# Kernel tuning notes

Measured on AMD Instinct MI355X. Metric: run time of the kernel, lower is better.

Reference implementation:

```python
"""Hybrid chunk-causal streaming encoder trunk (2 layers), Hymba-style parallel head groups.

Each layer: RMSNorm -> ONE combined input projection whose columns are partitioned among
three token-mixer head groups (GLA linear attention / Conformer convolution module /
chunked relative-bias attention) -> outputs concatenated -> ONE output projection ->
residual add; then RMSNorm -> squared-ReLU MLP -> residual add. Final RMSNorm.

Inputs:  x (BATCH, SEQ, D_MODEL) float32 plus per-layer parameters stacked on a leading
         DEPTH axis.
Output:  (BATCH, SEQ, D_MODEL).
All mixers are chunk-causal with CHUNK = 64 frames.
"""
import jax, jax.numpy as jnp
from jax import lax
import numpy as np

D_MODEL = 1024
BATCH = 8
SEQ = 4096
DEPTH = 2

CHUNK = 64
D_MIX = D_MODEL

GLA_DV = 96
GLA_DK = 48
GLA_WIDTH = 3 * D_MODEL // 8
GLA_HEADS = GLA_WIDTH // GLA_DV
GLA_KEY_WIDTH = GLA_HEADS * GLA_DK
GLA_GATE_RANK = 16
GLA_GATE_TAU = 16.0

CONV_WIDTH = D_MODEL // 4
CONV_KERNEL = 31

ATT_HEAD_DIM = 64
ATT_WIDTH = 3 * D_MODEL // 8
ATT_HEADS = ATT_WIDTH // ATT_HEAD_DIM
ATT_LEFT_CHUNKS = 8
ATT_BAND_CHUNKS = ATT_LEFT_CHUNKS + 1
ATT_BAND = ATT_BAND_CHUNKS * CHUNK
MAX_REL_DIST = 128
N_REL = 2 * MAX_REL_DIST + 1

D_FF = 4 * D_MODEL

EPS = 1e-6
NEG_INF = -1e30

IN_SIZES = (
    GLA_KEY_WIDTH,
    GLA_KEY_WIDTH,
    GLA_WIDTH,
    GLA_WIDTH,
    GLA_GATE_RANK,
    2 * CONV_WIDTH,
    ATT_WIDTH,
    ATT_WIDTH,
    ATT_WIDTH,
)
D_IN = int(sum(IN_SIZES))
IN_SPLITS = [int(s) for s in np.cumsum(IN_SIZES)[:-1]]


def rmsnorm(x, g):
    xf = x.astype(jnp.float32)
    y = xf * lax.rsqrt(jnp.mean(xf * xf, axis=-1, keepdims=True) + EPS)
    return (y * g.astype(jnp.float32)).astype(x.dtype)


def gla_mixer(q, k, v, g, gate_lr, w_gate, b_gate, out_norm):
    """Chunk-causal GLA: S_t = diag(alpha_t) S_{t-1} + k_t v_t^T; frame t reads the
    state at the end of its own chunk, o_t = q_t S_end(chunk(t))."""
    dtype = v.dtype
    B, S = q.shape[:2]
    nc = S // CHUNK
    f32 = jnp.float32
    shp_k = (B, nc, CHUNK, GLA_HEADS, GLA_DK)
    qf = q.astype(f32).reshape(shp_k) * (GLA_DK ** -0.5)
    kf = k.astype(f32).reshape(shp_k)
    vf = v.astype(f32).reshape(B, nc, CHUNK, GLA_HEADS, GLA_DV)
    z = gate_lr.astype(f32) @ w_gate.astype(f32) + b_gate.astype(f32)
    log_a = (jax.nn.log_sigmoid(z) / GLA_GATE_TAU).reshape(shp_k)
    cum = jnp.cumsum(log_a, axis=2)
    end = cum[:, :, -1:]
    k_dec = kf * jnp.exp(end - cum)
    chunk_decay = jnp.exp(end[:, :, 0])
    kv = jnp.einsum('bnchk,bnchv->bnhkv', k_dec, vf)

    def step(state, inp):
        a, kv_c = inp
        state = a[..., None] * state + kv_c
        return state, state

    init = jnp.zeros((B, GLA_HEADS, GLA_DK, GLA_DV), f32)
    _, states = lax.scan(step, init, (jnp.moveaxis(chunk_decay, 1, 0), jnp.moveaxis(kv, 1, 0)))
    o = jnp.einsum('bnchk,nbhkv->bnchv', qf, states)
    o = o.reshape(B, S, GLA_HEADS, GLA_DV)
    o = o * lax.rsqrt(jnp.mean(o * o, axis=-1, keepdims=True) + EPS)
    o = o.reshape(B, S, GLA_WIDTH) * out_norm.astype(f32)
    o = o * jax.nn.silu(g.astype(f32))
    return o.astype(dtype)


def conv_mixer(u, w_dw, b_dw, ln_g, ln_b):
    """Conformer conv module: GLU -> causal depthwise conv(31) -> LayerNorm -> swish.
    (its final pointwise projection is the conv block of the shared output projection)"""
    dtype = u.dtype
    a, b = jnp.split(u, 2, axis=-1)
    h = a * jax.nn.sigmoid(b)
    h = lax.conv_general_dilated(
        h, w_dw.reshape(CONV_KERNEL, 1, CONV_WIDTH).astype(h.dtype),
        window_strides=(1,), padding=((CONV_KERNEL - 1, 0),),
        dimension_numbers=('NWC', 'WIO', 'NWC'), feature_group_count=CONV_WIDTH)
    hf = h.astype(jnp.float32) + b_dw.astype(jnp.float32)
    mu = jnp.mean(hf, axis=-1, keepdims=True)
    var = jnp.mean(jnp.square(hf - mu), axis=-1, keepdims=True)
    hf = (hf - mu) * lax.rsqrt(var + EPS) * ln_g.astype(jnp.float32) + ln_b.astype(jnp.float32)
    return jax.nn.silu(hf).astype(dtype)


def chunk_attention(q, k, v, rel_bias):
    """Each chunk's queries attend to own chunk + previous 8 chunks (9-chunk key band),
    with a learned per-head bias indexed by clipped relative distance."""
    dtype = v.dtype
    B, S = q.shape[:2]
    nc = S // CHUNK
    shp = (B, nc, CHUNK, ATT_HEADS, ATT_HEAD_DIM)
    qc, kc, vc = q.reshape(shp), k.reshape(shp), v.reshape(shp)
    pad = ((0, 0), (ATT_LEFT_CHUNKS, 0), (0, 0), (0, 0), (0, 0))
    kp, vp = jnp.pad(kc, pad), jnp.pad(vc, pad)
    k_band = jnp.concatenate([kp[:, w:w + nc] for w in range(ATT_BAND_CHUNKS)], axis=2)
    v_band = jnp.concatenate([vp[:, w:w + nc] for w in range(ATT_BAND_CHUNKS)], axis=2)
    scores = jnp.einsum('bnqhd,bnkhd->bnhqk', qc, k_band).astype(jnp.float32) * (ATT_HEAD_DIM ** -0.5)
    q_pos = np.arange(CHUNK)[:, None]
    k_pos = np.arange(ATT_BAND)[None, :] - ATT_LEFT_CHUNKS * CHUNK
    rel_idx = np.clip(q_pos - k_pos, -MAX_REL_DIST, MAX_REL_DIST) + MAX_REL_DIST
    bias = rel_bias.astype(jnp.float32)[:, rel_idx]
    key_chunk = np.arange(nc)[:, None] - ATT_LEFT_CHUNKS + np.repeat(np.arange(ATT_BAND_CHUNKS), CHUNK)[None, :]
    valid = key_chunk >= 0
    scores = jnp.where(valid[None, :, None, None, :], scores + bias[None, None], NEG_INF)
    p = jax.nn.softmax(scores, axis=-1).astype(dtype)
    o = jnp.einsum('bnhqk,bnkhd->bnqhd', p, v_band)
    return o.reshape(B, S, ATT_WIDTH)


def sq_relu_mlp(x, w_up, w_down):
    h = jax.nn.relu(x @ w_up)
    return (h * h) @ w_down


def setup_inputs(seed: int = 0) -> dict:
    key = jax.random.key(seed)
    ks = jax.random.split(key, 20)
    f32 = jnp.float32
    nrm = lambda k, shape, s: (jax.random.normal(k, shape, f32) * s)
    return {
        "x": nrm(ks[0], (BATCH, SEQ, D_MODEL), 1.0),
        "norm_mix": 1.0 + nrm(ks[1], (DEPTH, D_MODEL), 0.01),
        "w_in": nrm(ks[2], (DEPTH, D_MODEL, D_IN), D_MODEL ** -0.5),
        "w_gla_gate": nrm(ks[3], (DEPTH, GLA_GATE_RANK, GLA_KEY_WIDTH), GLA_GATE_RANK ** -0.5),
        "b_gla_gate": nrm(ks[4], (DEPTH, GLA_KEY_WIDTH), 0.1),
        "gla_norm": 1.0 + nrm(ks[5], (DEPTH, GLA_WIDTH), 0.01),
        "w_dw": nrm(ks[6], (DEPTH, CONV_KERNEL, CONV_WIDTH), CONV_KERNEL ** -0.5),
        "b_dw": nrm(ks[7], (DEPTH, CONV_WIDTH), 0.01),
        "conv_ln_g": 1.0 + nrm(ks[8], (DEPTH, CONV_WIDTH), 0.01),
        "conv_ln_b": nrm(ks[9], (DEPTH, CONV_WIDTH), 0.01),
        "rel_bias": nrm(ks[10], (DEPTH, ATT_HEADS, N_REL), 0.1),
        "w_out": nrm(ks[11], (DEPTH, D_MIX, D_MODEL), D_MIX ** -0.5),
        "norm_ffn": 1.0 + nrm(ks[12], (DEPTH, D_MODEL), 0.01),
        "w_up": nrm(ks[13], (DEPTH, D_MODEL, D_FF), D_MODEL ** -0.5),
        "w_down": nrm(ks[14], (DEPTH, D_FF, D_MODEL), D_FF ** -0.5),
        "norm_final": 1.0 + nrm(ks[15], (D_MODEL,), 0.01),
    }


def reference(x, norm_mix, w_in, w_gla_gate, b_gla_gate, gla_norm, w_dw, b_dw,
              conv_ln_g, conv_ln_b, rel_bias, w_out, norm_ffn, w_up, w_down, norm_final):
    h = x
    for l in range(DEPTH):
        xn = rmsnorm(h, norm_mix[l])
        proj = xn @ w_in[l]
        (g_q, g_k, g_v, g_g, g_lr, c_u, a_q, a_k, a_v) = jnp.split(proj, IN_SPLITS, axis=-1)
        o_gla = gla_mixer(g_q, g_k, g_v, g_g, g_lr, w_gla_gate[l], b_gla_gate[l], gla_norm[l])
        o_conv = conv_mixer(c_u, w_dw[l], b_dw[l], conv_ln_g[l], conv_ln_b[l])
        o_att = chunk_attention(a_q, a_k, a_v, rel_bias[l])
        mixed = jnp.concatenate([o_gla, o_conv, o_att], axis=-1)
        h = h + mixed @ w_out[l]
        h = h + sq_relu_mlp(rmsnorm(h, norm_ffn[l]), w_up[l], w_down[l])
    return rmsnorm(h, norm_final)
```

## Files before the change

kernel.hip:

```cpp
#include <hip/hip_runtime.h>
#include <hip/hip_cooperative_groups.h>
#include <cstdio>
#include <cstdint>
namespace cg = cooperative_groups;
#ifndef USE_XCD
#define USE_XCD 1
#endif
#ifndef PROBE_DRY
#define PROBE_DRY 0
#endif
#ifndef WSTAG
#define WSTAG 1
#endif
#ifndef ATT_BLOCK
#define ATT_BLOCK 1
#endif
namespace pg8 {
#define PG8_LAS __attribute__((address_space(3)))
typedef unsigned short bf16_t;
typedef short bf16x8 __attribute__((ext_vector_type(8)));
typedef float f32x4 __attribute__((ext_vector_type(4)));
typedef unsigned u32x4 __attribute__((ext_vector_type(4)));
constexpr int BM = 256, BK = 64, HALF = 128, HTB = HALF * BK * 2  , STAGE_BYTES = 8 * HTB, NXCD = 8, WGM = 8;

__host__ __device__ __forceinline__ int lds_byte(int r, int c) { const int st = (r >> 4) * 2 + (c >> 5), rr = r & 15, cc = c & 31, ob = rr * 64 + cc * 2; return st * 1024 + (ob ^ (((ob >> 9) & 1) << 5)); }
__host__ __device__ __forceinline__ void stage_rc(int b, int& R, int& C) { const int st = b / 1024, sb = b % 1024, swz = sb ^ (((sb >> 9) & 1) << 5); R = (st >> 1) * 16 + swz / 64; C = (st & 1) * 32 + (swz % 64) / 2; }
__host__ __device__ __forceinline__ int perm32(int rho) { const int n = rho >> 4, i = rho & 15; return 8 * (i >> 2) + 4 * n + (i & 3); }

struct Unit { int pm, pn; };
struct Gemm { const bf16_t* A; const bf16_t* Bt; int M, N, K; };

struct StaticOrder {
    int nM, nN, nwg, G, c;
    __host__ __device__ void init(int M, int N, int G_, int c_) { nM = M / BM; nN = N / BM; nwg = nM * nN; G = G_; c = c_; }
    __host__ __device__ bool next(int i, Unit& u) const {
        const long L = (long)i * G + c; if (L >= nwg) return false;
        int wgid = (int)L; { const int q = nwg / NXCD, r = nwg % NXCD, xcd = wgid % NXCD, off = wgid / NXCD; wgid = (xcd < r ? xcd * (q + 1) : r * (q + 1) + (xcd - r) * q) + off; }
        const int nig = WGM * nN, gid = wgid / nig, fm = gid * WGM, gsz = (nM - fm) < WGM ? (nM - fm) : WGM;
        u.pm = fm + ((wgid % nig) % gsz); u.pn = (wgid % nig) / gsz; return true;
    }
    __device__ __forceinline__ void a_ready(const Unit&) const {}
    __device__ __forceinline__ void done(const Unit&) const {}
};

__device__ __forceinline__ unsigned cvt_pk_bf16(float lo, float hi) { unsigned r; asm volatile("v_cvt_pk_bf16_f32 %0, %1, %2" : "=v"(r) : "v"(lo), "v"(hi)); return r; }

__device__ __forceinline__ unsigned cvtpk2(float lo, float hi) { typedef float f2_t __attribute__((ext_vector_type(2))); typedef __bf16 b2_t __attribute__((ext_vector_type(2))); f2_t v = {lo, hi}; b2_t b = __builtin_convertvector(v, b2_t); return __builtin_bit_cast(unsigned, b); }
__device__ __forceinline__ float row_rstd16(const float* sspart, int row, int fq) {
    const f32x4 p = *(const f32x4*)(sspart + (size_t)row * 16 + 4 * fq);
    float s = (p[0] + p[1]) + (p[2] + p[3]);
    s += __shfl_xor(s, 16); s += __shfl_xor(s, 32);
    return __builtin_amdgcn_rsqf(s * (1.0f / 1024.0f) + 1e-6f);
}
template <int ACT, bool DRY = false> struct EpiScaleBf16 {
    static constexpr bool PERM = true, AFTER_DRAIN = false;
    bf16_t* O; int ldc; const float* sspart;
    __device__ __forceinline__ void operator()(const f32x4 (&acc)[2][2][4][2], const Unit& u, int wr, int wc, int fr, int fq) const {
        const int row0 = u.pm * BM + wr * 64 + fr; const int col0 = u.pn * BM + wc * 32 + 8 * fq;
        float rs[2][4];
#pragma unroll
        for (int ai = 0; ai < 2; ++ai)
#pragma unroll
            for (int m = 0; m < 4; ++m) { const f32x4 p = *(const f32x4*)(sspart + (size_t)(row0 + ai * HALF + m * 16) * 16 + 4 * fq); rs[ai][m] = (p[0] + p[1]) + (p[2] + p[3]); }
#pragma unroll
        for (int ai = 0; ai < 2; ++ai)
#pragma unroll
            for (int m = 0; m < 4; ++m) { float s = rs[ai][m]; s += __shfl_xor(s, 16); s += __shfl_xor(s, 32); rs[ai][m] = __builtin_amdgcn_rsqf(s * (1.0f / 1024.0f) + 1e-6f); }
#pragma unroll
        for (int ai = 0; ai < 2; ++ai)
#pragma unroll
            for (int m = 0; m < 4; ++m) { const int row = row0 + ai * HALF + m * 16; const float r = rs[ai][m];
                bf16_t* rowp = O + (size_t)row * ldc + col0;
#pragma unroll
                for (int bj = 0; bj < 2; ++bj) { f32x4 v0 = acc[ai][bj][m][0] * r, v1 = acc[ai][bj][m][1] * r;
                    if (ACT == 1) {
#pragma unroll
                        for (int e = 0; e < 4; ++e) { const float a = fmaxf(v0[e], 0.f), b = fmaxf(v1[e], 0.f); v0[e] = a * a; v1[e] = b * b; } }
                    u32x4 w; w.x = cvtpk2(v0[0], v0[1]); w.y = cvtpk2(v0[2], v0[3]); w.z = cvtpk2(v1[0], v1[1]); w.w = cvtpk2(v1[2], v1[3]);
                    if (!DRY || w.x == 0x7fc17fc1u) *(u32x4*)(rowp + bj * HALF) = w; } }
    }
};
struct EpiResid {
    static constexpr bool PERM = false, AFTER_DRAIN = false;
    bf16_t* hb; float* sspart;
    __device__ __forceinline__ void operator()(const f32x4 (&acc)[2][2][4][2], const Unit& u, int wr, int wc, int fr, int fq) const {
        typedef unsigned u32x2v __attribute__((ext_vector_type(2)));
        const int col0 = u.pn * BM + wc * 32 + 4 * fq;
#pragma unroll
        for (int ai = 0; ai < 2; ++ai) {
            u32x2v bs[4][2][2];
#pragma unroll
            for (int m = 0; m < 4; ++m) { const size_t off = (size_t)(u.pm * BM + ai * HALF + wr * 64 + m * 16 + fr) * 1024 + col0;
#pragma unroll
                for (int bj = 0; bj < 2; ++bj)
#pragma unroll
                    for (int n = 0; n < 2; ++n) bs[m][bj][n] = *(const u32x2v*)(hb + off + bj * HALF + n * 16); }
            asm volatile("" ::: "memory");
#pragma unroll
            for (int m = 0; m < 4; ++m) { const int r = u.pm * BM + ai * HALF + wr * 64 + m * 16 + fr; const size_t off = (size_t)r * 1024 + col0; float ss = 0.f;
#pragma unroll
                for (int bj = 0; bj < 2; ++bj)
#pragma unroll
                    for (int n = 0; n < 2; ++n) { const u32x2v b = bs[m][bj][n]; f32x4 o = acc[ai][bj][m][n];
                        o[0] += __uint_as_float(b.x << 16); o[1] += __uint_as_float(b.x & 0xffff0000u); o[2] += __uint_as_float(b.y << 16); o[3] += __uint_as_float(b.y & 0xffff0000u);
                        u32x2v w; w.x = cvtpk2(o[0], o[1]); w.y = cvtpk2(o[2], o[3]); *(u32x2v*)(hb + off + bj * HALF + n * 16) = w;
                        ss += (o[0] * o[0] + o[1] * o[1]) + (o[2] * o[2] + o[3] * o[3]); }
                ss += __shfl_xor(ss, 16); ss += __shfl_xor(ss, 32);
                if (fq == 0) sspart[(size_t)r * 16 + u.pn * 4 + wc] = ss; }
            asm volatile("" ::: "memory");
        }
    }
};
template <class Epi, class Sched, bool ALIGN_EPI = false, bool SP2 = false>
__device__ __forceinline__ void gemm_phase(PG8_LAS unsigned char* lds, const Gemm g, const Sched& S, const Epi& E) {
    int tid_ = threadIdx.x; asm volatile("" : "+v"(tid_));
    const int tid = tid_, wid = __builtin_amdgcn_readfirstlane(tid >> 6), lane = tid & 63, wr = wid >> 2, wc = wid & 3, fr = lane & 15, fq = lane >> 4;
    const int K = g.K, nt = K / BK;
    unsigned voffA[2], voffB[2];
#pragma unroll
    for (int i = 0; i < 2; ++i) { int R, C; stage_rc(tid * 16 + i * 8192, R, C); const int Rb = Epi::PERM ? ((R & ~31) + perm32(R & 31)) : R;
        voffA[i] = (unsigned)(R * K + C) * 2u; voffB[i] = (unsigned)(Rb * K + C) * 2u; }
    const size_t kstep = (size_t)(BK * 2);
    const size_t hstep = (size_t)HALF * K * 2;
    const size_t tstep = 2 * hstep;
    const unsigned ldsw = (unsigned)wid * 1024u;
    const int aoff = lds_byte(wr * 64 + fr, fq * 8), boff = lds_byte(wc * 32 + fr, fq * 8);
#define PG8_SA(b, h) (((b) * 2 + (h)) * HTB)
#define PG8_SB(b, h) ((4 + (b) * 2 + (h)) * HTB)
#define PG8_STAGE(bufoff, gbase, voff) do { _Pragma("unroll") for (int _i = 0; _i < 2; ++_i) \
        __builtin_amdgcn_global_load_lds((const unsigned*)((const char*)(gbase) + (voff)[_i]), (PG8_LAS unsigned*)(lds + (bufoff) + ldsw + _i * 8192), 16, 0, 0); } while (0)
#define PG8_LDA(dst, b, h) do { _Pragma("unroll") for (int m = 0; m < 4; ++m) _Pragma("unroll") for (int k = 0; k < 2; ++k) dst[m][k] = *(const PG8_LAS bf16x8*)(lds + PG8_SA(b, h) + aoff + m * 2048 + k * 1024); } while (0)
#define PG8_LDB(dst, b, h) do { _Pragma("unroll") for (int n = 0; n < 2; ++n) _Pragma("unroll") for (int k = 0; k < 2; ++k) dst[n][k] = *(const PG8_LAS bf16x8*)(lds + PG8_SB(b, h) + boff + n * 2048 + k * 1024); } while (0)
#define PG8_MMA(ai, bj, At, Bt) do { __builtin_amdgcn_s_setprio(1); _Pragma("unroll") for (int m = 0; m < 4; ++m) _Pragma("unroll") for (int n = 0; n < 2; ++n) _Pragma("unroll") for (int k = 0; k < 2; ++k) \
        acc[ai][bj][m][n] = __builtin_amdgcn_mfma_f32_16x16x32_bf16(Bt[n][k], At[m][k], acc[ai][bj][m][n], 0, 0, 0); __builtin_amdgcn_s_setprio(0); } while (0)
#define PG8_WAIT_V(n) asm volatile("s_waitcnt vmcnt(" #n ")" ::: "memory")
#define PG8_WAIT_L(n) asm volatile("s_waitcnt lgkmcnt(" #n ")" ::: "memory")
#define PG8_BAR __builtin_amdgcn_s_barrier()
#define PG8_SCHED __builtin_amdgcn_sched_barrier(0)
    Unit cur, nxt; int ui = 0;
    if (!S.next(0, cur)) return;
    f32x4 acc[2][2][4][2];
#pragma unroll
    for (int a = 0; a < 2; ++a)
#pragma unroll
        for (int b = 0; b < 2; ++b)
#pragma unroll
            for (int m = 0; m < 4; ++m)
#pragma unroll
                for (int n = 0; n < 2; ++n) acc[a][b][m][n] = (f32x4){0.f, 0.f, 0.f, 0.f};
    bf16x8 At[4][2], B0[2][2], B1[2][2];
// ... 138 lines not shown
        u32x4 o; o.x = cvtpk(s[0 * 33], s[1 * 33]); o.y = cvtpk(s[2 * 33], s[3 * 33]); o.z = cvtpk(s[4 * 33], s[5 * 33]); o.w = cvtpk(s[6 * 33], s[7 * 33]);
        *(u32x4*)(WT + (size_t)(dst_row0 + n) * K + k0 + 8 * c) = o; }
    LDS_FENCE();
}
__device__ __forceinline__ void p0_copy_item(const float* W, int ldw, int src0, const float* gain, LAS float* scr, int k0, int lane) {
#pragma unroll
    for (int i = 0; i < 32; ++i) { const int kk = 2 * i + (lane >> 5); const float g = gain ? gain[k0 + kk] : 1.f;
        scr[kk * 33 + (lane & 31)] = W[(size_t)(k0 + kk) * ldw + src0 + (lane & 31)] * g; }
}
__device__ __forceinline__ void p0_weights(CArgs* ka, LAS float* scr, int lo, int hi, int gw, int ngw, int lane) {
    constexpr int I_IN = 16 * 96, I_OUT = 16 * 32, I_UP = 16 * 128, I_DN = 64 * 32, I_L = I_IN + I_OUT + I_UP + I_DN;
    unsigned char* ws = ka->ws;
    for (int it = lo + gw; it < hi; it += ngw) {
        const int l = it / I_L; int r = it - l * I_L;
        unsigned char* wl = ws + WS_W + (size_t)l * W_LAYER;
        if (r < I_IN) {
            const int kb = r / 96, nb = r % 96, k0 = 64 * kb, n0 = 32 * nb;
            const float* W = ka->in[2] + (size_t)l * DM * DIN_SRC; const float* gain = ka->in[1] + l * DM;
            if (n0 < GZ) p0_copy_item(W, DIN_SRC, n0, gain, scr, k0, lane);
            else if (n0 < CU) {
                const float* wg = ka->in[3] + (size_t)l * 16 * 192; const int j = n0 - GZ + (lane & 31);
                float wgc[16];
#pragma unroll
                for (int q = 0; q < 16; ++q) wgc[q] = wg[q * 192 + j];
#pragma unroll 4
                for (int i = 0; i < 32; ++i) { const int kk = 2 * i + (lane >> 5); const f32x4* wr = (const f32x4*)(W + (size_t)(k0 + kk) * DIN_SRC + 1152); float s = 0.f;
#pragma unroll
                    for (int q = 0; q < 4; ++q) { const f32x4 wv = wr[q]; s += (wv[0] * wgc[4 * q] + wv[1] * wgc[4 * q + 1]) + (wv[2] * wgc[4 * q + 2] + wv[3] * wgc[4 * q + 3]); }
                    scr[kk * 33 + (lane & 31)] = s * gain[k0 + kk]; }
            }
            else if (n0 < PEND) p0_copy_item(W, DIN_SRC, n0 - CU + 1168, gain, scr, k0, lane);
            else {
#pragma unroll 8
                for (int i = 0; i < 32; ++i) scr[(2 * i + (lane >> 5)) * 33 + (lane & 31)] = 0.f;
            }
            p0_store_tile(scr, (bf16*)(wl + W_IN), DM, n0, k0, lane);
            continue;
        }
        r -= I_IN;
        if (r < I_OUT) { const int kb = r / 32, nb = r % 32; p0_copy_item(ka->in[11] + (size_t)l * DM * DM, DM, 32 * nb, kb < 6 ? ka->in[5] + l * 384 : nullptr, scr, 64 * kb, lane);     p0_store_tile(scr, (bf16*)(wl + W_OUT), DM, 32 * nb, 64 * kb, lane); continue; }
        r -= I_OUT;
        if (r < I_UP) { const int kb = r / 128, nb = r % 128; p0_copy_item(ka->in[13] + (size_t)l * DM * FF, FF, 32 * nb, ka->in[12] + l * DM, scr, 64 * kb, lane); p0_store_tile(scr, (bf16*)(wl + W_UP), DM, 32 * nb, 64 * kb, lane); continue; }
        r -= I_UP;
        { const int kb = r / 32, nb = r % 32; p0_copy_item(ka->in[14] + (size_t)l * FF * DM, DM, 32 * nb, nullptr, scr, 64 * kb, lane); p0_store_tile(scr, (bf16*)(wl + W_DN), FF, 32 * nb, 64 * kb, lane); }
    }
}
__device__ __forceinline__ void p0_rows(const float* x, bf16* hb, float* sspart, int gw, int ngw, int lane) {
    for (int m0 = gw; m0 < MTOK; m0 += 4 * ngw) {
        f32x4 v[4][4];
#pragma unroll
        for (int q = 0; q < 4; ++q) { int m = m0 + q * ngw; m = m < MTOK ? m : m0; const f32x4* xr = (const f32x4*)(x + (size_t)m * DM) + lane;
#pragma unroll
            for (int j = 0; j < 4; ++j) v[q][j] = xr[64 * j]; }
#pragma unroll
        for (int q = 0; q < 4; ++q) { const int m = m0 + q * ngw; if (m < MTOK) {
            float s = 0.f;
#pragma unroll
            for (int j = 0; j < 4; ++j) s += (v[q][j][0] * v[q][j][0] + v[q][j][1] * v[q][j][1]) + (v[q][j][2] * v[q][j][2] + v[q][j][3] * v[q][j][3]);
            s = wave_sum(s);
            u32x2* o = (u32x2*)(hb + (size_t)m * DM) + lane;
#pragma unroll
            for (int j = 0; j < 4; ++j) { u32x2 w; w.x = cvtpk(v[q][j][0], v[q][j][1]); w.y = cvtpk(v[q][j][2], v[q][j][3]); o[64 * j] = w; }
            if (lane < 16) sspart[(size_t)m * 16 + lane] = s * (1.0f / 16.0f); } }
    }
}
__device__ __forceinline__ void final_rows(float* out, const bf16* hb, const float* sspart, const float* g, int gw, int ngw, int lane) {
    f32x4 gv[4];
#pragma unroll
    for (int j = 0; j < 4; ++j) gv[j] = ((const f32x4*)g)[lane + 64 * j];
    for (int m0 = gw; m0 < MTOK; m0 += 4 * ngw) {
        u32x2 v[4][4]; float ps[4];
#pragma unroll
        for (int q = 0; q < 4; ++q) { int m = m0 + q * ngw; m = m < MTOK ? m : m0; const u32x2* xr = (const u32x2*)(hb + (size_t)m * DM) + lane;
            ps[q] = lane < 16 ? sspart[(size_t)m * 16 + lane] : 0.f;
#pragma unroll
            for (int j = 0; j < 4; ++j) v[q][j] = xr[64 * j]; }
#pragma unroll
        for (int q = 0; q < 4; ++q) { const int m = m0 + q * ngw; if (m < MTOK) {
            const float rs = __builtin_amdgcn_rsqf(wave_sum(ps[q]) * (1.0f / 1024.0f) + EPS);
            f32x4* xr = (f32x4*)(out + (size_t)m * DM) + lane;
#pragma unroll
            for (int j = 0; j < 4; ++j) { f32x4 o; o[0] = bflo(v[q][j].x); o[1] = bfhi(v[q][j].x); o[2] = bflo(v[q][j].y); o[3] = bfhi(v[q][j].y); xr[64 * j] = o * rs * gv[j]; } } }
    }
}

__device__ __forceinline__ void conv_item(const bf16* proj, const float* wdw, const float* bdw, const float* lng, const float* lnb, bf16* mixed, LAS unsigned char* lds, int bc, int tid, int wave, int lane) {
    asm volatile("" : "+v"(lane), "+v"(tid));
    const int c = bc & 63; const size_t tokb = (size_t)(bc >> 6) * SEQ; const int t0 = c * 64;
    LAS float* gl = (LAS float*)lds;
    const int c4 = lane * 4;
    f32x4 wr[31];
#pragma unroll
    for (int j = 0; j < 31; ++j) wr[j] = *(const f32x4*)(wdw + j * 256 + c4);
    const f32x4 bias = *(const f32x4*)(bdw + c4);
    const f32x4 g = *(const f32x4*)(lng + c4), be = *(const f32x4*)(lnb + c4);
    {
        u32x2 av[12], gv[12];
#pragma unroll
        for (int ii = 0; ii < 12; ++ii) { const int idx = tid + ii * 512, row = idx >> 6, c4 = (idx & 63) * 4; int t = t0 - 30 + row; t = t < 0 ? 0 : (row > 93 ? t0 : t);
            const bf16* p = proj + (tokb + t) * LDP + CU + c4; av[ii] = *(const u32x2*)p; gv[ii] = *(const u32x2*)(p + 256); }
#pragma unroll
        for (int ii = 0; ii < 12; ++ii) { const int idx = tid + ii * 512, row = idx >> 6, c4 = (idx & 63) * 4, t = t0 - 30 + row;
            const u32x2 a = av[ii], g = gv[ii];
            const float a0 = bflo(a.x), a1 = bfhi(a.x), a2 = bflo(a.y), a3 = bfhi(a.y), g0 = bflo(g.x), g1 = bfhi(g.x), g2 = bflo(g.y), g3 = bfhi(g.y);
            f32x4 v; v[0] = a0 / (1.f + __expf(-g0)); v[1] = a1 / (1.f + __expf(-g1)); v[2] = a2 / (1.f + __expf(-g2)); v[3] = a3 / (1.f + __expf(-g3));
            if (t < 0) v = (f32x4){0.f, 0.f, 0.f, 0.f};
            if (row < 94) *(LAS f32x4*)(gl + row * 256 + c4) = v; }
    }
    __syncthreads();
#pragma nounroll
    for (int tq = 0; tq < 2; ++tq) {
        f32x4 acc[4];
#pragma unroll
        for (int to = 0; to < 4; ++to) acc[to] = bias;
        const LAS float* gp = gl + (8 * wave + 4 * tq) * 256 + c4;
#pragma unroll
        for (int rin = 0; rin < 34; ++rin) { const f32x4 x = *(const LAS f32x4*)(gp + rin * 256);
#pragma unroll
            for (int to = 0; to < 4; ++to) { const int j = rin - to; if (j >= 0 && j <= 30) acc[to] += wr[j] * x; }
            if ((rin & 7) == 7) asm volatile("" ::: "memory"); }
#pragma unroll
        for (int to = 0; to < 4; ++to) {
            const f32x4 a = acc[to]; const float mean = wave_sum((a[0] + a[1]) + (a[2] + a[3])) * (1.0f / 256.0f);
            const f32x4 d = a - mean; const float var = wave_sum((d[0] * d[0] + d[1] * d[1]) + (d[2] * d[2] + d[3] * d[3])) * (1.0f / 256.0f);
            const float rs = __builtin_amdgcn_rsqf(var + EPS);
            f32x4 y = d * rs * g + be;
#pragma unroll
            for (int e = 0; e < 4; ++e) y[e] = y[e] / (1.f + __expf(-y[e]));
            u32x2 w; w.x = cvtpk(y[0], y[1]); w.y = cvtpk(y[2], y[3]);
            *(u32x2*)(mixed + (tokb + t0 + 8 * wave + 4 * tq + to) * DM + MIX_CONV + c4) = w;
        }
    }
    __syncthreads();
}

#define GLDS16(gp, lp) __builtin_amdgcn_global_load_lds((const unsigned*)(gp), (LAS unsigned*)(lp), 16, 0, 0)
__device__ __forceinline__ void attn_unit(const bf16* proj, bf16* mixed, const LAS float* biasT, LAS unsigned char* vimg, int u, int lane) {
    asm volatile("" : "+v"(lane));
    const int half = u & 1; int t = u >> 1; const int h = t % 6; t /= 6; const int c = t & 63;
    const int r32 = lane & 31, hi = lane >> 5;
    const size_t tok0 = (size_t)t * 64;
    const int iq = 32 * half + r32;
    const bf16* qp = proj + (tok0 + iq) * LDP + AQ + h * 64 + 8 * hi;
    bf16x8 qf[4];
#pragma unroll
    for (int ks = 0; ks < 4; ++ks) qf[ks] = *(const bf16x8*)(qp + 16 * ks);
    float mrun = -1e30f, lrun = 0.f; f32x16 o0, o1;
#pragma unroll
    for (int r = 0; r < 16; ++r) { o0[r] = 0.f; o1[r] = 0.f; }
    const LAS float* bh = biasT + h * 260;
    const unsigned trb = ((lane >> 4) & 1) * 32 + (lane & 3) * 8 + (4 * hi + ((lane & 15) >> 2)) * 64;
    const float C2 = 0.125f * LOG2E;
    const int w0 = (c < 8 ? 8 - c : 0);
// ... 54 lines not shown
            u32x4 a, b;
            a.x = cvtpk(s0[8 * s2 + 0], s0[8 * s2 + 1]); a.y = cvtpk(s0[8 * s2 + 2], s0[8 * s2 + 3]); a.z = cvtpk(s0[8 * s2 + 4], s0[8 * s2 + 5]); a.w = cvtpk(s0[8 * s2 + 6], s0[8 * s2 + 7]);
            b.x = cvtpk(s1[8 * s2 + 0], s1[8 * s2 + 1]); b.y = cvtpk(s1[8 * s2 + 2], s1[8 * s2 + 3]); b.z = cvtpk(s1[8 * s2 + 4], s1[8 * s2 + 5]); b.w = cvtpk(s1[8 * s2 + 6], s1[8 * s2 + 7]);
            pf[0][s2] = __builtin_bit_cast(bf16x8, a); pf[1][s2] = __builtin_bit_cast(bf16x8, b);
        }
        asm volatile("s_waitcnt vmcnt(16)" ::: "memory");
        const LAS unsigned char* vc = vimg + buf * 8192;
#pragma unroll
        for (int kb = 0; kb < 2; ++kb)
#pragma unroll
            for (int s2 = 0; s2 < 2; ++s2) {
                const unsigned off = (4 * kb + 2 * s2) * 512 + trb;
                const bf16x8 v0 = cat8(trrd(vc + off), trrd(vc + off + 512));
                const bf16x8 v1 = cat8(trrd(vc + 4096 + off), trrd(vc + 4096 + off + 512));
                o0 = MFMA32(v0, pf[kb][s2], o0); o1 = MFMA32(v1, pf[kb][s2], o1);
            }
#pragma unroll
        for (int kb = 0; kb < 2; ++kb)
#pragma unroll
            for (int ks = 0; ks < 4; ++ks) kf[kb][ks] = kn[kb][ks];
        buf ^= 1;
    }
    lrun += __shfl_xor(lrun, 32);
    const float inv = 1.0f / lrun;
    bf16* op = mixed + (tok0 + iq) * DM + MIX_ATT + h * 64 + 4 * hi;
#pragma unroll
    for (int rg = 0; rg < 4; ++rg) {
        u32x2 w0v, w1v;
        w0v.x = cvtpk(o0[4 * rg] * inv, o0[4 * rg + 1] * inv); w0v.y = cvtpk(o0[4 * rg + 2] * inv, o0[4 * rg + 3] * inv);
        w1v.x = cvtpk(o1[4 * rg] * inv, o1[4 * rg + 1] * inv); w1v.y = cvtpk(o1[4 * rg + 2] * inv, o1[4 * rg + 3] * inv);
        *(u32x2*)(op + 8 * rg) = w0v; *(u32x2*)(op + 32 + 8 * rg) = w1v;
    }
    asm volatile("s_waitcnt vmcnt(0) lgkmcnt(0)" ::: "memory");
}

__device__ __forceinline__ void attn_block_unit(const bf16* proj, bf16* mixed, const LAS float* biasT, LAS unsigned char* ring, int u, int wave, int lane) {
    asm volatile("" : "+v"(lane));
    const int h = u % 6; const int bg = u / 6; const int g = bg & 15, b = bg >> 4;
    const int qc = wave >> 1, half = wave & 1;
    const int r32 = lane & 31, hi = lane >> 5;
    const size_t tokg = (size_t)b * SEQ + (size_t)g * 256;
    const int tlo = (g < 2) ? 8 - 4 * g : 0;
    const int ntile = 12 - tlo;
    const unsigned kdo = (unsigned)(32 * (wave >> 2) + r32) * LDP + 16u * (wave & 3) + 8u * hi;
    const unsigned vdo = (unsigned)(16 * (wave & 3) + 8 * hi + (r32 >> 2)) * LDP + 32u * (wave >> 2) + 8u * (lane & 3) + (unsigned)(AV - AK);
#define ATT_ISSUE(t_, st_) do { const bf16* kt_ = proj + (tokg + (size_t)(t_) * 64 - 512) * LDP + AK + h * 64; \
        GLDS16(kt_ + kdo, ring + (st_) * 16384 + wave * 1024); GLDS16(kt_ + vdo, ring + (st_) * 16384 + 8192 + wave * 1024); } while (0)
    const int iq = 32 * half + r32;
    const bf16* qp = proj + (tokg + qc * 64 + iq) * LDP + AQ + h * 64 + 8 * hi;
    bf16x8 qf[4];
#pragma unroll
    for (int ks = 0; ks < 4; ++ks) qf[ks] = *(const bf16x8*)(qp + 16 * ks);
    asm volatile("" ::: "memory");
    ATT_ISSUE(tlo, 0); ATT_ISSUE(tlo + 1, 1); ATT_ISSUE(tlo + 2, 2);
    asm volatile("" ::: "memory");
    float mrun = -1e30f, lrun = 0.f; f32x16 o0, o1;
#pragma unroll
    for (int r = 0; r < 16; ++r) { o0[r] = 0.f; o1[r] = 0.f; }
    const LAS float* bh = biasT + h * 260;
    const unsigned trb = ((lane >> 4) & 1) * 32 + (lane & 3) * 8 + (4 * hi + ((lane & 15) >> 2)) * 64;
    const float C2 = 0.125f * LOG2E;
    for (int j = 0; j < ntile; ++j) {
        const int left = ntile - 1 - j;
        if (left >= 2) asm volatile("s_waitcnt vmcnt(4) lgkmcnt(0)\n\ts_barrier" ::: "memory");
        else if (left == 1) asm volatile("s_waitcnt vmcnt(2) lgkmcnt(0)\n\ts_barrier" ::: "memory");
        else asm volatile("s_waitcnt vmcnt(0) lgkmcnt(0)\n\ts_barrier" ::: "memory");
        if (j + 3 < ntile) { ATT_ISSUE(tlo + j + 3, (j + 3) & 3); }
        asm volatile("" ::: "memory");
        const int w = tlo + j - qc;
        if (w >= 0 && w <= 8) {
            const LAS unsigned char* kc = ring + (j & 3) * 16384; const LAS unsigned char* vc = kc + 8192;
            bf16x8 kf[2][4];
#pragma unroll
            for (int kb = 0; kb < 2; ++kb)
#pragma unroll
                for (int ks = 0; ks < 4; ++ks) kf[kb][ks] = *(const LAS bf16x8*)(kc + (kb * 4 + ks) * 1024 + 16 * lane);
            f32x16 s0, s1;
#pragma unroll
            for (int r = 0; r < 16; ++r) { s0[r] = 0.f; s1[r] = 0.f; }
#pragma unroll
            for (int ks = 0; ks < 4; ++ks) { s0 = MFMA32(kf[0][ks], qf[ks], s0); s1 = MFMA32(kf[1][ks], qf[ks], s1); }
            const int relb = (8 - w) * 64 + iq;
            float tm = -1e30f;
            if (w <= 5) {
                const float bc = bh[256];
#pragma unroll
                for (int r = 0; r < 16; ++r) { s0[r] = s0[r] * C2 + bc; s1[r] = s1[r] * C2 + bc; tm = fmaxf(tm, fmaxf(s0[r], s1[r])); }
            } else {
                float bv0[16], bv1[16];
#pragma unroll
                for (int r = 0; r < 16; ++r) { const int j0 = crow(r, hi); int i0 = relb - j0, i1 = relb - j0 - 32; i0 = (i0 > 128 ? 128 : i0) + 128; i1 = (i1 > 128 ? 128 : i1) + 128;
                    bv0[r] = bh[i0]; bv1[r] = bh[i1]; }
#pragma unroll
                for (int r = 0; r < 16; ++r) { s0[r] = s0[r] * C2 + bv0[r]; s1[r] = s1[r] * C2 + bv1[r]; tm = fmaxf(tm, fmaxf(s0[r], s1[r])); }
            }
            tm = fmaxf(tm, __shfl_xor(tm, 32));
            const float mn = fmaxf(mrun, tm); const float sc = __builtin_amdgcn_exp2f(mrun - mn); mrun = mn;
            float ps = 0.f;
#pragma unroll
            for (int r = 0; r < 16; ++r) { s0[r] = __builtin_amdgcn_exp2f(s0[r] - mn); s1[r] = __builtin_amdgcn_exp2f(s1[r] - mn); ps += s0[r] + s1[r]; o0[r] *= sc; o1[r] *= sc; }
            lrun = lrun * sc + ps;
            bf16x8 pf[2][2];
#pragma unroll
            for (int s2 = 0; s2 < 2; ++s2) {
                u32x4 a, bb;
                a.x = cvtpk(s0[8 * s2 + 0], s0[8 * s2 + 1]); a.y = cvtpk(s0[8 * s2 + 2], s0[8 * s2 + 3]); a.z = cvtpk(s0[8 * s2 + 4], s0[8 * s2 + 5]); a.w = cvtpk(s0[8 * s2 + 6], s0[8 * s2 + 7]);
                bb.x = cvtpk(s1[8 * s2 + 0], s1[8 * s2 + 1]); bb.y = cvtpk(s1[8 * s2 + 2], s1[8 * s2 + 3]); bb.z = cvtpk(s1[8 * s2 + 4], s1[8 * s2 + 5]); bb.w = cvtpk(s1[8 * s2 + 6], s1[8 * s2 + 7]);
                pf[0][s2] = __builtin_bit_cast(bf16x8, a); pf[1][s2] = __builtin_bit_cast(bf16x8, bb);
            }
#pragma unroll
            for (int kb = 0; kb < 2; ++kb)
#pragma unroll
                for (int s2 = 0; s2 < 2; ++s2) {
                    const unsigned off = (4 * kb + 2 * s2) * 512 + trb;
                    const bf16x8 v0 = cat8(trrd(vc + off), trrd(vc + off + 512));
                    const bf16x8 v1 = cat8(trrd(vc + 4096 + off), trrd(vc + 4096 + off + 512));
                    o0 = MFMA32(v0, pf[kb][s2], o0); o1 = MFMA32(v1, pf[kb][s2], o1);
                }
        }
    }
#undef ATT_ISSUE
    lrun += __shfl_xor(lrun, 32);
    const float inv = 1.0f / lrun;
    bf16* op = mixed + (tokg + qc * 64 + iq) * DM + MIX_ATT + h * 64 + 4 * hi;
#pragma unroll
    for (int rg = 0; rg < 4; ++rg) {
        u32x2 w0v, w1v;
        w0v.x = cvtpk(o0[4 * rg] * inv, o0[4 * rg + 1] * inv); w0v.y = cvtpk(o0[4 * rg + 2] * inv, o0[4 * rg + 3] * inv);
        w1v.x = cvtpk(o1[4 * rg] * inv, o1[4 * rg + 1] * inv); w1v.y = cvtpk(o1[4 * rg + 2] * inv, o1[4 * rg + 3] * inv);
        *(u32x2*)(op + 8 * rg) = w0v; *(u32x2*)(op + 32 + 8 * rg) = w1v;
    }
    asm volatile("s_waitcnt lgkmcnt(0)\n\ts_barrier" ::: "memory");
}

__device__ __forceinline__ void gla_kv_item(const bf16* proj, const float* bgate, float* kvT, float* decay, LAS unsigned char* vimg, int it, int lane) {
    asm volatile("" : "+v"(lane));
    const int h = it & 3; const size_t tok0 = (size_t)(it >> 2) * 64;
    const int r32 = lane & 31, hi = lane >> 5;
    LDS_FENCE();
    {
        const int kc = lane < 48 ? lane : 47;
        const bf16* zp = proj + tok0 * LDP + GZ + h * 48 + kc; const bf16* kp = proj + tok0 * LDP + GK + h * 48 + kc;
        const float bz = bgate[h * 48 + kc];
        float suf = 0.f;
#pragma unroll 32
        for (int t = 63; t >= 0; --t) {
            const float z = bf2f(zp[(size_t)t * LDP]) + bz, kk = bf2f(kp[(size_t)t * LDP]);
            const float la = (fminf(z, 0.f) - __logf(1.f + __expf(-fabsf(z)))) * (1.0f / 16.0f);
            const float kd = kk * __expf(suf); suf += la;
            if (lane < 48) *(LAS bf16*)(vimg + kc * 144 + t * 2) = (bf16)(cvtpk(kd, 0.f) & 0xffffu);
        }
        if (lane < 48) decay[(size_t)it * 48 + kc] = __expf(suf);
    }
    LDS_FENCE();
    bf16x8 kfr[2][4];
#pragma unroll
    for (int kb = 0; kb < 2; ++kb)
#pragma unroll
        for (int s = 0; s < 4; ++s) { const int kc = 32 * kb + r32; const int kcc = kc < 48 ? kc : 47;
            u32x4 a = *(const LAS u32x4*)(vimg + kcc * 144 + (16 * s + 8 * hi) * 2);
            if (kc >= 48) a = (u32x4){0u, 0u, 0u, 0u};
            kfr[kb][s] = __builtin_bit_cast(bf16x8, a); }
    LDS_FENCE();
#pragma unroll
    for (int i = 0; i < 12; ++i) { const int id = i * 64 + lane, t = id / 12, ch = id - 12 * t;
        const u32x4 val = *(const u32x4*)(proj + (tok0 + t) * LDP + GV + h * 96 + 8 * ch);
        *(LAS u32x4*)(vimg + (ch >> 2) * 4096 + (t >> 3) * 512 + (t & 7) * 64 + (ch & 3) * 16) = val; }
    f32x16 acc[3][2];
#pragma unroll
    for (int vb = 0; vb < 3; ++vb)
#pragma unroll
        for (int kb = 0; kb < 2; ++kb)
#pragma unroll
            for (int r = 0; r < 16; ++r) acc[vb][kb][r] = 0.f;
    LDS_FENCE();
    const unsigned trb = ((lane >> 4) & 1) * 32 + (lane & 3) * 8 + ((lane & 15) >> 2) * 64 + hi * 512;
#pragma unroll
    for (int s = 0; s < 4; ++s)
#pragma unroll
        for (int vb = 0; vb < 3; ++vb) { const unsigned off = vb * 4096 + (2 * s) * 512 + trb;
            const bf16x8 vf = cat8(trrd(vimg + off), trrd(vimg + off + 256));
            acc[vb][0] = MFMA32(vf, kfr[0][s], acc[vb][0]); acc[vb][1] = MFMA32(vf, kfr[1][s], acc[vb][1]); }
    float* dst = kvT + (size_t)it * 4608;
#pragma unroll
    for (int vb = 0; vb < 3; ++vb)
#pragma unroll
        for (int r = 0; r < 16; ++r) { const int v = 32 * vb + crow(r, hi);
            dst[v * 48 + r32] = acc[vb][0][r];
            if (r32 < 16) dst[v * 48 + 32 + r32] = acc[vb][1][r]; }
    LDS_FENCE();
}
__device__ __forceinline__ void gla_scan(const float* kvT, const float* decay, bf16* St, int gtid, int nthr) {
    for (int e = gtid; e < 32 * 4608; e += nthr) {
        const int bh = e / 4608, rem = e - bh * 4608, k = rem % 48, b = bh >> 2, h = bh & 3;
        float st = 0.f;
#pragma nounroll
        for (int c0 = 0; c0 < 64; c0 += 16) {
            float kv[16], dc[16];
#pragma unroll
            for (int j = 0; j < 16; ++j) { const size_t it = (size_t)(((b * 64 + c0 + j) << 2) + h); kv[j] = kvT[it * 4608 + rem]; dc[j] = decay[it * 48 + k]; }
#pragma unroll
            for (int j = 0; j < 16; ++j) { const size_t it = (size_t)(((b * 64 + c0 + j) << 2) + h); st = dc[j] * st + kv[j]; St[it * 4608 + rem] = (bf16)(cvtpk(st, 0.f) & 0xffffu); }
        }
    }
}
__device__ __forceinline__ void gla_out_item(const bf16* proj, const bf16* St, bf16* mixed, int it, int lane) {
    asm volatile("" : "+v"(lane));
    const int h = it & 3; const size_t tok0 = (size_t)(it >> 2) * 64;
    const int r32 = lane & 31, hi = lane >> 5;
    bf16x8 af[3][3], bq[2][3]; u32x2 gg[2][3][4];
#pragma unroll
    for (int vb = 0; vb < 3; ++vb)
#pragma unroll
        for (int ks = 0; ks < 3; ++ks) af[vb][ks] = *(const bf16x8*)(St + (size_t)it * 4608 + (32 * vb + r32) * 48 + 16 * ks + 8 * hi);
#pragma unroll
    for (int tb = 0; tb < 2; ++tb)
#pragma unroll
        for (int ks = 0; ks < 3; ++ks) bq[tb][ks] = *(const bf16x8*)(proj + (tok0 + 32 * tb + r32) * LDP + GQ + h * 48 + 16 * ks + 8 * hi);
#pragma unroll
    for (int tb = 0; tb < 2; ++tb)
#pragma unroll
        for (int vb = 0; vb < 3; ++vb)
#pragma unroll
            for (int rg = 0; rg < 4; ++rg) gg[tb][vb][rg] = *(const u32x2*)(proj + (tok0 + 32 * tb + r32) * LDP + GG + h * 96 + 32 * vb + 8 * rg + 4 * hi);
    f32x16 acc[3][2];
#pragma unroll
    for (int vb = 0; vb < 3; ++vb)
#pragma unroll
        for (int tb = 0; tb < 2; ++tb)
#pragma unroll
            for (int r = 0; r < 16; ++r) acc[vb][tb][r] = 0.f;
#pragma unroll
    for (int ks = 0; ks < 3; ++ks)
#pragma unroll
        for (int vb = 0; vb < 3; ++vb)
#pragma unroll
            for (int tb = 0; tb < 2; ++tb) acc[vb][tb] = MFMA32(af[vb][ks], bq[tb][ks], acc[vb][tb]);
    const float QS = 0.14433756729740643f;
#pragma unroll
    for (int tb = 0; tb < 2; ++tb) {
        float ss = 0.f;
#pragma unroll
        for (int vb = 0; vb < 3; ++vb)
#pragma unroll
            for (int r = 0; r < 16; ++r) { const float x = acc[vb][tb][r] * QS; acc[vb][tb][r] = x; ss += x * x; }
        ss += __shfl_xor(ss, 32);
        const float rn = __builtin_amdgcn_rsqf(ss * (1.0f / 96.0f) + EPS);
        const size_t tok = tok0 + 32 * tb + r32;
#pragma unroll
        for (int vb = 0; vb < 3; ++vb)
#pragma unroll
            for (int rg = 0; rg < 4; ++rg) { const int v0 = 32 * vb + 8 * rg + 4 * hi; const u32x2 g = gg[tb][vb][rg];
                const float g0 = bflo(g.x), g1 = bfhi(g.x), g2 = bflo(g.y), g3 = bfhi(g.y);
                const float y0 = acc[vb][tb][4 * rg + 0] * rn * (g0 / (1.f + __expf(-g0)));
                const float y1 = acc[vb][tb][4 * rg + 1] * rn * (g1 / (1.f + __expf(-g1)));
                const float y2 = acc[vb][tb][4 * rg + 2] * rn * (g2 / (1.f + __expf(-g2)));
                const float y3 = acc[vb][tb][4 * rg + 3] * rn * (g3 / (1.f + __expf(-g3)));
                u32x2 w; w.x = cvtpk(y0, y1); w.y = cvtpk(y2, y3);
                *(u32x2*)(mixed + tok * DM + MIX_GLA + h * 96 + v0) = w; }
    }
}
#define XB_TMO      128
#define XB_XCNT(j)  (256  + 64 * (j))
#define XB_XSUB(j)  (1280 + 64 * (j))
#define XB_XGEN(j)  (2304 + 64 * (j))
#define XB_TOP      3328
#define XB_TOPGEN   3392
#define XCD_BAR_WORDS 3456
#define XB_SPIN_CAP (1u << 18)

__device__ __forceinline__ unsigned xb_ld(unsigned* p)              { return __hip_atomic_load(p, __ATOMIC_RELAXED, __HIP_MEMORY_SCOPE_AGENT); }
__device__ __forceinline__ unsigned xb_add(unsigned* p, unsigned v) { return __hip_atomic_fetch_add(p, v, __ATOMIC_RELAXED, __HIP_MEMORY_SCOPE_AGENT); }
__device__ __forceinline__ unsigned xb_xcc_id() { return (unsigned)__builtin_amdgcn_s_getreg((3 << 11) | 20) & 0xFu; }
#define XB_SPIN(cond, bar) do { unsigned _sp = 0; while (cond) { __builtin_amdgcn_s_sleep(1); \
    if ((++_sp & 255u) == 0u) { if (xb_ld(&(bar)[XB_TMO])) break; if (_sp > XB_SPIN_CAP) { atomicAdd(&(bar)[XB_TMO], 1u); break; } } } } while (0)

struct XcdBarrier {
// ... 246 lines not shown
```

Measured before the change: 2.082 ms.

## Batch global loads with asm barriers, lazy softmax rescale, prescale Q, disable WSTAG

Adds empty asm register constraints after grouped global loads in the norm, epilogue, conv, GLA chunk, scan and output paths, so all loads issue before any use and their latencies overlap. In attention, Q is prescaled once by the softmax constant, the per-element score scaling is dropped, and the running-max rescale runs only when the tile max exceeds the running max by more than 8 (lazy rescaling). The GLA decay loop preloads 32 z/k values per half and writes LDS from all lanes. WSTAG defaults to 0. Risks include higher register pressure and a change in bf16 rounding from scaling Q before the MFMA.

```diff
diff --git a/kernel.hip b/kernel.hip
--- a/kernel.hip
+++ b/kernel.hip
@@ -10,7 +10,7 @@
 #define PROBE_DRY 0
 #endif
 #ifndef WSTAG
-#define WSTAG 1
+#define WSTAG 0
 #endif
 #ifndef ATT_BLOCK
 #define ATT_BLOCK 1
@@ -57,11 +57,16 @@
     bf16_t* O; int ldc; const float* sspart;
     __device__ __forceinline__ void operator()(const f32x4 (&acc)[2][2][4][2], const Unit& u, int wr, int wc, int fr, int fq) const {
         const int row0 = u.pm * BM + wr * 64 + fr; const int col0 = u.pn * BM + wc * 32 + 8 * fq;
-        float rs[2][4];
+        float rs[2][4]; f32x4 pp[2][4];
 #pragma unroll
         for (int ai = 0; ai < 2; ++ai)
 #pragma unroll
-            for (int m = 0; m < 4; ++m) { const f32x4 p = *(const f32x4*)(sspart + (size_t)(row0 + ai * HALF + m * 16) * 16 + 4 * fq); rs[ai][m] = (p[0] + p[1]) + (p[2] + p[3]); }
+            for (int m = 0; m < 4; ++m) pp[ai][m] = *(const f32x4*)(sspart + (size_t)(row0 + ai * HALF + m * 16) * 16 + 4 * fq);
+        asm volatile("" : "+v"(pp[0][0]), "+v"(pp[0][1]), "+v"(pp[0][2]), "+v"(pp[0][3]), "+v"(pp[1][0]), "+v"(pp[1][1]), "+v"(pp[1][2]), "+v"(pp[1][3]));
+#pragma unroll
+        for (int ai = 0; ai < 2; ++ai)
+#pragma unroll
+            for (int m = 0; m < 4; ++m) { const f32x4 p = pp[ai][m]; rs[ai][m] = (p[0] + p[1]) + (p[2] + p[3]); }
 #pragma unroll
         for (int ai = 0; ai < 2; ++ai)
 #pragma unroll
@@ -95,7 +100,8 @@
                 for (int bj = 0; bj < 2; ++bj)
 #pragma unroll
                     for (int n = 0; n < 2; ++n) bs[m][bj][n] = *(const u32x2v*)(hb + off + bj * HALF + n * 16); }
-            asm volatile("" ::: "memory");
+            asm volatile("" : "+v"(bs[0][0][0]), "+v"(bs[0][0][1]), "+v"(bs[0][1][0]), "+v"(bs[0][1][1]), "+v"(bs[1][0][0]), "+v"(bs[1][0][1]), "+v"(bs[1][1][0]), "+v"(bs[1][1][1]),
+                             "+v"(bs[2][0][0]), "+v"(bs[2][0][1]), "+v"(bs[2][1][0]), "+v"(bs[2][1][1]), "+v"(bs[3][0][0]), "+v"(bs[3][0][1]), "+v"(bs[3][1][0]), "+v"(bs[3][1][1]) :: "memory");
 #pragma unroll
             for (int m = 0; m < 4; ++m) { const int r = u.pm * BM + ai * HALF + wr * 64 + m * 16 + fr; const size_t off = (size_t)r * 1024 + col0; float ss = 0.f;
 #pragma unroll
@@ -340,6 +346,8 @@
         for (int q = 0; q < 4; ++q) { int m = m0 + q * ngw; m = m < MTOK ? m : m0; const f32x4* xr = (const f32x4*)(x + (size_t)m * DM) + lane;
 #pragma unroll
             for (int j = 0; j < 4; ++j) v[q][j] = xr[64 * j]; }
+        asm volatile("" : "+v"(v[0][0]), "+v"(v[0][1]), "+v"(v[0][2]), "+v"(v[0][3]), "+v"(v[1][0]), "+v"(v[1][1]), "+v"(v[1][2]), "+v"(v[1][3]),
+                         "+v"(v[2][0]), "+v"(v[2][1]), "+v"(v[2][2]), "+v"(v[2][3]), "+v"(v[3][0]), "+v"(v[3][1]), "+v"(v[3][2]), "+v"(v[3][3]));
 #pragma unroll
         for (int q = 0; q < 4; ++q) { const int m = m0 + q * ngw; if (m < MTOK) {
             float s = 0.f;
@@ -363,6 +371,8 @@
             ps[q] = lane < 16 ? sspart[(size_t)m * 16 + lane] : 0.f;
 #pragma unroll
             for (int j = 0; j < 4; ++j) v[q][j] = xr[64 * j]; }
+        asm volatile("" : "+v"(v[0][0]), "+v"(v[0][1]), "+v"(v[0][2]), "+v"(v[0][3]), "+v"(v[1][0]), "+v"(v[1][1]), "+v"(v[1][2]), "+v"(v[1][3]),
+                         "+v"(v[2][0]), "+v"(v[2][1]), "+v"(v[2][2]), "+v"(v[2][3]), "+v"(v[3][0]), "+v"(v[3][1]), "+v"(v[3][2]), "+v"(v[3][3]), "+v"(ps[0]), "+v"(ps[1]), "+v"(ps[2]), "+v"(ps[3]));
 #pragma unroll
         for (int q = 0; q < 4; ++q) { const int m = m0 + q * ngw; if (m < MTOK) {
             const float rs = __builtin_amdgcn_rsqf(wave_sum(ps[q]) * (1.0f / 1024.0f) + EPS);
@@ -387,6 +397,8 @@
 #pragma unroll
         for (int ii = 0; ii < 12; ++ii) { const int idx = tid + ii * 512, row = idx >> 6, c4 = (idx & 63) * 4; int t = t0 - 30 + row; t = t < 0 ? 0 : (row > 93 ? t0 : t);
             const bf16* p = proj + (tokb + t) * LDP + CU + c4; av[ii] = *(const u32x2*)p; gv[ii] = *(const u32x2*)(p + 256); }
+        asm volatile("" : "+v"(av[0]), "+v"(av[1]), "+v"(av[2]), "+v"(av[3]), "+v"(av[4]), "+v"(av[5]), "+v"(av[6]), "+v"(av[7]), "+v"(av[8]), "+v"(av[9]), "+v"(av[10]), "+v"(av[11]),
+                         "+v"(gv[0]), "+v"(gv[1]), "+v"(gv[2]), "+v"(gv[3]), "+v"(gv[4]), "+v"(gv[5]), "+v"(gv[6]), "+v"(gv[7]), "+v"(gv[8]), "+v"(gv[9]), "+v"(gv[10]), "+v"(gv[11]));
 #pragma unroll
         for (int ii = 0; ii < 12; ++ii) { const int idx = tid + ii * 512, row = idx >> 6, c4 = (idx & 63) * 4, t = t0 - 30 + row;
             const u32x2 a = av[ii], g = gv[ii];
@@ -547,6 +559,12 @@
 #pragma unroll
     for (int ks = 0; ks < 4; ++ks) qf[ks] = *(const bf16x8*)(qp + 16 * ks);
     asm volatile("" ::: "memory");
+    { const float C2q = 0.125f * LOG2E;
+#pragma unroll
+      for (int ks = 0; ks < 4; ++ks) { u32x4 q4 = __builtin_bit_cast(u32x4, qf[ks]);
+#pragma unroll
+          for (int e = 0; e < 4; ++e) q4[e] = cvtpk(bflo(q4[e]) * C2q, bfhi(q4[e]) * C2q);
+          qf[ks] = __builtin_bit_cast(bf16x8, q4); } }
     ATT_ISSUE(tlo, 0); ATT_ISSUE(tlo + 1, 1); ATT_ISSUE(tlo + 2, 2);
     asm volatile("" ::: "memory");
     float mrun = -1e30f, lrun = 0.f; f32x16 o0, o1;
@@ -554,7 +572,6 @@
     for (int r = 0; r < 16; ++r) { o0[r] = 0.f; o1[r] = 0.f; }
     const LAS float* bh = biasT + h * 260;
     const unsigned trb = ((lane >> 4) & 1) * 32 + (lane & 3) * 8 + (4 * hi + ((lane & 15) >> 2)) * 64;
-    const float C2 = 0.125f * LOG2E;
     for (int j = 0; j < ntile; ++j) {
         const int left = ntile - 1 - j;
         if (left >= 2) asm volatile("s_waitcnt vmcnt(4) lgkmcnt(0)\n\ts_barrier" ::: "memory");
@@ -576,25 +593,31 @@
 #pragma unroll
             for (int ks = 0; ks < 4; ++ks) { s0 = MFMA32(kf[0][ks], qf[ks], s0); s1 = MFMA32(kf[1][ks], qf[ks], s1); }
             const int relb = (8 - w) * 64 + iq;
-            float tm = -1e30f;
+            float tm = -1e30f, boff = 0.f;
             if (w <= 5) {
-                const float bc = bh[256];
-#pragma unroll
-                for (int r = 0; r < 16; ++r) { s0[r] = s0[r] * C2 + bc; s1[r] = s1[r] * C2 + bc; tm = fmaxf(tm, fmaxf(s0[r], s1[r])); }
+                boff = bh[256];
+#pragma unroll
+                for (int r = 0; r < 16; ++r) tm = fmaxf(tm, fmaxf(s0[r], s1[r]));
+                tm += boff;
             } else {
                 float bv0[16], bv1[16];
 #pragma unroll
                 for (int r = 0; r < 16; ++r) { const int j0 = crow(r, hi); int i0 = relb - j0, i1 = relb - j0 - 32; i0 = (i0 > 128 ? 128 : i0) + 128; i1 = (i1 > 128 ? 128 : i1) + 128;
                     bv0[r] = bh[i0]; bv1[r] = bh[i1]; }
 #pragma unroll
-                for (int r = 0; r < 16; ++r) { s0[r] = s0[r] * C2 + bv0[r]; s1[r] = s1[r] * C2 + bv1[r]; tm = fmaxf(tm, fmaxf(s0[r], s1[r])); }
+                for (int r = 0; r < 16; ++r) { s0[r] += bv0[r]; s1[r] += bv1[r]; tm = fmaxf(tm, fmaxf(s0[r], s1[r])); }
             }
             tm = fmaxf(tm, __shfl_xor(tm, 32));
-            const float mn = fmaxf(mrun, tm); const float sc = __builtin_amdgcn_exp2f(mrun - mn); mrun = mn;
+            if (__any(tm > mrun + 8.0f)) {
+                const float mn = fmaxf(mrun, tm); const float sc = __builtin_amdgcn_exp2f(mrun - mn); mrun = mn; lrun *= sc;
+#pragma unroll
+                for (int r = 0; r < 16; ++r) { o0[r] *= sc; o1[r] *= sc; }
+            }
+            const float sub = mrun - boff;
             float ps = 0.f;
 #pragma unroll
-            for (int r = 0; r < 16; ++r) { s0[r] = __builtin_amdgcn_exp2f(s0[r] - mn); s1[r] = __builtin_amdgcn_exp2f(s1[r] - mn); ps += s0[r] + s1[r]; o0[r] *= sc; o1[r] *= sc; }
-            lrun = lrun * sc + ps;
+            for (int r = 0; r < 16; ++r) { s0[r] = __builtin_amdgcn_exp2f(s0[r] - sub); s1[r] = __builtin_amdgcn_exp2f(s1[r] - sub); ps += s0[r] + s1[r]; }
+            lrun += ps;
             bf16x8 pf[2][2];
 #pragma unroll
             for (int s2 = 0; s2 < 2; ++s2) {
@@ -638,12 +661,18 @@
         const bf16* zp = proj + tok0 * LDP + GZ + h * 48 + kc; const bf16* kp = proj + tok0 * LDP + GK + h * 48 + kc;
         const float bz = bgate[h * 48 + kc];
         float suf = 0.f;
-#pragma unroll 32
-        for (int t = 63; t >= 0; --t) {
-            const float z = bf2f(zp[(size_t)t * LDP]) + bz, kk = bf2f(kp[(size_t)t * LDP]);
-            const float la = (fminf(z, 0.f) - __logf(1.f + __expf(-fabsf(z)))) * (1.0f / 16.0f);
-            const float kd = kk * __expf(suf); suf += la;
-            if (lane < 48) *(LAS bf16*)(vimg + kc * 144 + t * 2) = (bf16)(cvtpk(kd, 0.f) & 0xffffu);
+#pragma unroll
+        for (int hb2 = 1; hb2 >= 0; --hb2) {
+            bf16 zr[32], kr[32];
+#pragma unroll
+            for (int i = 0; i < 32; ++i) { zr[i] = zp[(size_t)(32 * hb2 + i) * LDP]; kr[i] = kp[(size_t)(32 * hb2 + i) * LDP]; }
+            asm volatile("" ::: "memory");
+#pragma unroll
+            for (int i = 31; i >= 0; --i) { const int t = 32 * hb2 + i;
+                const float z = bf2f(zr[i]) + bz, kk = bf2f(kr[i]);
+                const float la = (fminf(z, 0.f) - __logf(1.f + __expf(-fabsf(z)))) * (1.0f / 16.0f);
+                const float kd = kk * __expf(suf); suf += la;
+                *(LAS bf16*)(vimg + lane * 144 + t * 2) = (bf16)(cvtpk(kd, 0.f) & 0xffffu); }
         }
         if (lane < 48) decay[(size_t)it * 48 + kc] = __expf(suf);
     }
@@ -657,10 +686,12 @@
             if (kc >= 48) a = (u32x4){0u, 0u, 0u, 0u};
             kfr[kb][s] = __builtin_bit_cast(bf16x8, a); }
     LDS_FENCE();
-#pragma unroll
-    for (int i = 0; i < 12; ++i) { const int id = i * 64 + lane, t = id / 12, ch = id - 12 * t;
-        const u32x4 val = *(const u32x4*)(proj + (tok0 + t) * LDP + GV + h * 96 + 8 * ch);
-        *(LAS u32x4*)(vimg + (ch >> 2) * 4096 + (t >> 3) * 512 + (t & 7) * 64 + (ch & 3) * 16) = val; }
+    { u32x4 val[12];
+#pragma unroll
+      for (int i = 0; i < 12; ++i) { const int id = i * 64 + lane, t = id / 12, ch = id - 12 * t; val[i] = *(const u32x4*)(proj + (tok0 + t) * LDP + GV + h * 96 + 8 * ch); }
+      asm volatile("" : "+v"(val[0]), "+v"(val[1]), "+v"(val[2]), "+v"(val[3]), "+v"(val[4]), "+v"(val[5]), "+v"(val[6]), "+v"(val[7]), "+v"(val[8]), "+v"(val[9]), "+v"(val[10]), "+v"(val[11]));
+#pragma unroll
+      for (int i = 0; i < 12; ++i) { const int id = i * 64 + lane, t = id / 12, ch = id - 12 * t; *(LAS u32x4*)(vimg + (ch >> 2) * 4096 + (t >> 3) * 512 + (t & 7) * 64 + (ch & 3) * 16) = val[i]; } }
     f32x16 acc[3][2];
 #pragma unroll
     for (int vb = 0; vb < 3; ++vb)
@@ -694,6 +725,8 @@
             float kv[16], dc[16];
 #pragma unroll
             for (int j = 0; j < 16; ++j) { const size_t it = (size_t)(((b * 64 + c0 + j) << 2) + h); kv[j] = kvT[it * 4608 + rem]; dc[j] = decay[it * 48 + k]; }
+            asm volatile("" : "+v"(kv[0]), "+v"(kv[1]), "+v"(kv[2]), "+v"(kv[3]), "+v"(kv[4]), "+v"(kv[5]), "+v"(kv[6]), "+v"(kv[7]), "+v"(kv[8]), "+v"(kv[9]), "+v"(kv[10]), "+v"(kv[11]), "+v"(kv[12]), "+v"(kv[13]), "+v"(kv[14]), "+v"(kv[15]),
+                             "+v"(dc[0]), "+v"(dc[1]), "+v"(dc[2]), "+v"(dc[3]), "+v"(dc[4]), "+v"(dc[5]), "+v"(dc[6]), "+v"(dc[7]), "+v"(dc[8]), "+v"(dc[9]), "+v"(dc[10]), "+v"(dc[11]), "+v"(dc[12]), "+v"(dc[13]));
 #pragma unroll
             for (int j = 0; j < 16; ++j) { const size_t it = (size_t)(((b * 64 + c0 + j) << 2) + h); st = dc[j] * st + kv[j]; St[it * 4608 + rem] = (bf16)(cvtpk(st, 0.f) & 0xffffu); }
         }
@@ -718,6 +751,8 @@
         for (int vb = 0; vb < 3; ++vb)
 #pragma unroll
             for (int rg = 0; rg < 4; ++rg) gg[tb][vb][rg] = *(const u32x2*)(proj + (tok0 + 32 * tb + r32) * LDP + GG + h * 96 + 32 * vb + 8 * rg + 4 * hi);
+    asm volatile("" : "+v"(af[0][0]), "+v"(af[0][1]), "+v"(af[0][2]), "+v"(af[1][0]), "+v"(af[1][1]), "+v"(af[1][2]), "+v"(af[2][0]), "+v"(af[2][1]), "+v"(af[2][2]),
+                     "+v"(bq[0][0]), "+v"(bq[0][1]), "+v"(bq[0][2]), "+v"(bq[1][0]), "+v"(bq[1][1]), "+v"(bq[1][2]));
     f32x16 acc[3][2];
 #pragma unroll
     for (int vb = 0; vb < 3; ++vb)
```

Measured after the change: 2.010 ms. 3.5% less time.
